# Optimization experiments

Measured on AMD Instinct MI355X. Metric: run time of the kernel, lower is better.

The kernel has to match this reference:

```python
import jax, jax.numpy as jnp
from jax import lax
import numpy as np

D_MODEL = 2048
BATCH = 2
SEQ = 4096
DEPTH = 2
DEC_BATCH = 8
DEC_SEQ = 4096

D_FF = 5632
NORM_EPS = 1e-6

ATT_GROUPS = ((128, 1), (512, 4), (2048, 16))
N_ATT_GROUPS = 3
ATT_HEADS = 4
ATT_HEAD_DIM = 128
ATT_OUT_WIDTH = ATT_HEADS * ATT_HEAD_DIM
ATT_QKV_WIDTH = N_ATT_GROUPS * ATT_OUT_WIDTH

RET_HEADS = 4
RET_DK = 128
RET_DV = 256
RET_CHUNK = 128
RET_QK_WIDTH = RET_HEADS * RET_DK
RET_V_WIDTH = RET_HEADS * RET_DV
RET_NORM_EPS = 1e-5

RWKV_HEADS = 8
RWKV_N = 64
RWKV_WIDTH = RWKV_HEADS * RWKV_N
RWKV_DECAY_RANK = 64
RWKV_A_RANK = 64
RWKV_GATE_RANK = 128
RWKV_CONV = 3
RWKV_CONV_CH = 3 * RWKV_WIDTH + 2 * RWKV_DECAY_RANK + 2 * RWKV_A_RANK + RWKV_GATE_RANK
RWKV_NORM_EPS = 64e-5

N_BRANCH = 3
IN_SPLITS = (ATT_QKV_WIDTH, ATT_QKV_WIDTH, ATT_QKV_WIDTH, RET_QK_WIDTH, RET_QK_WIDTH, RET_V_WIDTH, RET_V_WIDTH, RWKV_CONV_CH, N_BRANCH * D_MODEL)
D_IN = 15744


def _offsets(sizes):
    out, acc = [], 0
    for n in sizes[:-1]:
        acc += n
        out.append(acc)
    return out


def _rms_norm(x, gain):
    x32 = x.astype(jnp.float32)
    y = x32 * lax.rsqrt(jnp.mean(x32 * x32, axis=-1, keepdims=True) + NORM_EPS)
    return (y * gain.astype(jnp.float32)).astype(x.dtype)


def _head_norm(y, gain, eps):
    mu = jnp.mean(y, axis=-1, keepdims=True)
    var = jnp.mean(jnp.square(y - mu), axis=-1, keepdims=True)
    return (y - mu) * lax.rsqrt(var + eps) * gain.astype(jnp.float32)


def _swiglu(x, w_gate, w_up, w_down):
    return (jax.nn.silu(x @ w_gate) * (x @ w_up)) @ w_down


def _alibi_slopes():
    n = N_ATT_GROUPS * ATT_HEADS
    return jnp.asarray(np.power(np.float32(2.0), -8.0 * np.arange(1, n + 1, dtype=np.float32) / n), jnp.float32)


def _dilated_group_attention(q, k, v, window, dilation, slopes):
    b, s, h, dh = q.shape
    half = window // (2 * dilation)
    blk = half
    sub_len = s // dilation
    nb = -(-sub_len // blk)
    lp = nb * blk

    def to_phase(t):
        t = t.reshape(b, sub_len, dilation, h, dh).transpose(0, 2, 1, 3, 4)
        t = jnp.pad(t, ((0, 0), (0, 0), (0, lp - sub_len), (0, 0), (0, 0)))
        return t.reshape(b, dilation, nb, blk, h, dh)

    def band(t):
        tp = jnp.pad(t, ((0, 0), (0, 0), (1, 1), (0, 0), (0, 0), (0, 0)))
        return jnp.concatenate([tp[:, :, :-2], tp[:, :, 1:-1], tp[:, :, 2:]], axis=3)

    qb = to_phase(q)
    kband = band(to_phase(k))
    vband = band(to_phase(v))
    scores = jnp.einsum('bpnqhd,bpnkhd->bpnhqk', qb, kband, preferred_element_type=jnp.float32) * (dh ** -0.5)
    qi = jnp.arange(blk)[:, None]
    kj = jnp.arange(3 * blk)[None, :]
    rel = kj - blk - qi
    key_idx = jnp.arange(nb)[:, None, None] * blk + (kj - blk)[None]
    valid = (jnp.abs(rel)[None] <= half) & (key_idx >= 0) & (key_idx < sub_len)
    dist = (dilation * jnp.abs(rel)).astype(jnp.float32)
    bias = -slopes[:, None, None] * dist[None]
    scores = jnp.where(valid[None, None, :, None], scores + bias[None, None, None], -jnp.inf)
    lse = jax.nn.logsumexp(scores, axis=-1)
    probs = jnp.exp(scores - lse[..., None])
    out = jnp.einsum('bpnhqk,bpnkhd->bpnqhd', probs.astype(v.dtype), vband, preferred_element_type=jnp.float32)

    def from_phase(t):
        t = t.reshape((b, dilation, lp) + t.shape[4:])[:, :, :sub_len]
        t = jnp.swapaxes(t, 1, 2)
        return t.reshape((b, s) + t.shape[3:])

    return from_phase(out), from_phase(jnp.swapaxes(lse, 3, 4))


def _dilated_attention(q, k, v):
    slopes = _alibi_slopes()
    outs, lses = [], []
    for g, (window, dilation) in enumerate(ATT_GROUPS):
        o, l = _dilated_group_attention(q[:, :, g], k[:, :, g], v[:, :, g], window, dilation, slopes[g * ATT_HEADS:(g + 1) * ATT_HEADS])
        outs.append(o)
        lses.append(l)
    weights = jax.nn.softmax(jnp.stack(lses, axis=0), axis=0)
    return jnp.einsum('gbsh,gbshd->bshd', weights, jnp.stack(outs, axis=0))


def _retention(q, k, v, decay_logit):
    b, s, h, dk = q.shape
    dv = v.shape[-1]
    c = RET_CHUNK
    nc = s // c
    f32 = jnp.float32

    def both(t):
        t = t.astype(f32)
        return jnp.stack([t, t[:, ::-1]], axis=0).reshape(2, b, nc, c, h, t.shape[-1])

    qd, kd, vd = both(q), both(k * (dk ** -0.5)), both(v)
    log_g = jax.nn.log_sigmoid(decay_logit.astype(f32))
    pos = jnp.arange(c, dtype=f32)
    diff = pos[:, None] - pos[None, :]
    dmat = jnp.where(diff >= 0, jnp.exp(jnp.maximum(diff, 0.0)[None, None] * log_g[:, :, None, None]), 0.0)
    scores = jnp.einsum('zbnihd,zbnjhd->zbnhij', qd, kd) * dmat[:, None, None]
    inner = jnp.einsum('zbnhij,zbnjhe->zbnihe', scores, vd)
    zeta = jnp.exp((c - 1 - pos)[None, :, None] * log_g[:, None, :])
    xi = jnp.exp((pos + 1)[None, :, None] * log_g[:, None, :])
    chunk_kv = jnp.einsum('zbnjhd,zbnjhe,zjh->nzbhde', kd, vd, zeta)
    g_chunk = jnp.exp(c * log_g)[:, None, :, None, None]

    def step(state, kv):
        return g_chunk * state + kv, state

    _, prev = lax.scan(step, jnp.zeros((2, b, h, dk, dv), f32), chunk_kv)
    cross = jnp.einsum('zbnihd,nzbhde->zbnihe', qd, prev) * xi[:, None, None, :, :, None]
    ret = (inner + cross).reshape(2, b, s, h, dv)
    return ret[0] + ret[1][:, ::-1]


def _rwkv7(feats, p):
    b, s, _ = feats.shape
    f32 = jnp.float32
    dtype = feats.dtype
    feats = lax.conv_general_dilated(feats, p['rwkv_conv'][:, None, :].astype(dtype), window_strides=(1,), padding=((RWKV_CONV // 2, RWKV_CONV // 2),), dimension_numbers=('NWC', 'WIO', 'NWC'), feature_group_count=RWKV_CONV_CH)
    r, k, v, w_lo, a_lo, g_lo = jnp.split(feats, _offsets((RWKV_WIDTH, RWKV_WIDTH, RWKV_WIDTH, 2 * RWKV_DECAY_RANK, 2 * RWKV_A_RANK, RWKV_GATE_RANK)), axis=-1)
    w_lo = w_lo.reshape(b, s, 2, RWKV_DECAY_RANK).astype(f32)
    a_lo = a_lo.reshape(b, s, 2, RWKV_A_RANK).astype(f32)
    logw = -jax.nn.softplus(-(p['rwkv_w0'].astype(f32) + jnp.einsum('bszr,zrc->bszc', jnp.tanh(w_lo), p['rwkv_w2'].astype(f32)))) - 0.5
    decay = jnp.exp(-jnp.exp(logw))
    a = jax.nn.sigmoid(p['rwkv_a0'].astype(f32) + jnp.einsum('bszr,zrc->bszc', a_lo, p['rwkv_a2'].astype(f32)))
    g = jax.nn.sigmoid(g_lo.astype(f32)) @ p['rwkv_g2'].astype(f32)

    def heads(t):
        return t.reshape(t.shape[:-1] + (RWKV_HEADS, RWKV_N))

    k32 = k.astype(f32)
    kk = heads(k32 * p['rwkv_k_k'].astype(f32))
    kk = kk * lax.rsqrt(jnp.sum(kk * kk, axis=-1, keepdims=True) + 1e-12)
    k_dir = heads(k32[:, :, None, :] * (1.0 + (a - 1.0) * p['rwkv_k_a'].astype(f32)))
    r_h = heads(r.astype(f32))
    v_h = heads(v.astype(f32))

    def per_dir(t):
        t = jnp.transpose(t, (1, 2, 0, 3, 4))
        return jnp.stack([t[:, 0], t[::-1, 1]], axis=1)

    def shared(t):
        t = jnp.swapaxes(t, 0, 1)
        return jnp.stack([t, t[::-1]], axis=1)

    xs = (per_dir(heads(decay)), per_dir(k_dir), shared(v_h), shared(r_h), shared(kk), per_dir(heads(a)))

    def step(state, inp):
        w_t, k_t, v_t, r_t, kk_t, a_t = inp
        sa = jnp.einsum('zbhvk,zbhk->zbhv', state, -kk_t)
        state = state * w_t[..., None, :] + sa[..., :, None] * (kk_t * a_t)[..., None, :] + v_t[..., :, None] * k_t[..., None, :]
        return state, jnp.einsum('zbhvk,zbhk->zbhv', state, r_t)

    _, ys = lax.scan(step, jnp.zeros((2, b, RWKV_HEADS, RWKV_N, RWKV_N), f32), xs)
    y = jnp.swapaxes(ys[:, 0] + ys[::-1, 1], 0, 1)
    y = _head_norm(y, heads(p['rwkv_ln_w']), RWKV_NORM_EPS) + heads(p['rwkv_ln_b'].astype(f32))
    bonus = jnp.sum(r_h[:, :, None] * k_dir * p['rwkv_r_k'].astype(f32), axis=-1, keepdims=True)
    y = y + jnp.sum(bonus, axis=2) * v_h
    return (y.reshape(b, s, RWKV_WIDTH) * g).astype(dtype)


def _encoder_layer(x, p):
    b, s, _ = x.shape
    f32 = jnp.float32
    x = x + 0.5 * _swiglu(_rms_norm(x, p['ffn1_norm']), p['ffn1_w_gate'], p['ffn1_w_up'], p['ffn1_w_down'])
    u = _rms_norm(x, p['mix_norm'])
    proj = u @ p['w_in']
    aq, ak, av, rq, rk, rv, rg, cfeat, gate_logits = jnp.split(proj, _offsets(IN_SPLITS), axis=-1)
    att_shape = (b, s, N_ATT_GROUPS, ATT_HEADS, ATT_HEAD_DIM)
    y_a = _dilated_attention(aq.reshape(att_shape), ak.reshape(att_shape), av.reshape(att_shape))
    y_a = y_a.reshape(b, s, ATT_OUT_WIDTH).astype(x.dtype)
    ret = _retention(rq.reshape(b, s, RET_HEADS, RET_DK), rk.reshape(b, s, RET_HEADS, RET_DK), rv.reshape(b, s, RET_HEADS, RET_DV), p['ret_decay_logit'])
    y_b = (jax.nn.silu(rg.astype(f32)) * _head_norm(ret, p['ret_norm'], RET_NORM_EPS).reshape(b, s, RET_V_WIDTH)).astype(x.dtype)
    y_c = _rwkv7(cfeat, p)
    gates = jax.nn.sigmoid(gate_logits.reshape(b, s, N_BRANCH, D_MODEL))
    merged = (gates[:, :, 0] * (y_a @ p['w_branch_a']) + gates[:, :, 1] * (y_b @ p['w_branch_b']) + gates[:, :, 2] * (y_c @ p['w_branch_c']))
    x = x + merged @ p['w_out']
    x = x + 0.5 * _swiglu(_rms_norm(x, p['ffn2_norm']), p['ffn2_w_gate'], p['ffn2_w_up'], p['ffn2_w_down'])
    return x


def setup_inputs(seed: int = 0) -> dict:
    key = jax.random.key(seed)
    ks = iter(jax.random.split(key, 40))
    f32 = jnp.float32

    def nrm(shape, scale):
        return scale * jax.random.normal(next(ks), shape, f32)

    def gain(shape):
        return 1.0 + 0.02 * jax.random.normal(next(ks), shape, f32)

    ret_base = jnp.log(jnp.power(2.0, 5.0 + jnp.arange(RET_HEADS, dtype=f32)) - 1.0)
    conv_base = jnp.array([0.25, 0.5, 0.25], f32)[None, :, None]
# ... rest of the reference not shown
```

## Files before the change

kernel.hip:

```cpp
#include <hip/hip_runtime.h>
#include <cstdio>
#include <cstdint>

#ifndef MK_PER_PHASE_LAUNCH
#define MK_PER_PHASE_LAUNCH 0
#endif
#ifndef MK_REP_SCAN
#define MK_REP_SCAN 1
#endif
#ifndef MK_REP_ATT
#define MK_REP_ATT 1
#endif
#ifndef MK_REP_RET
#define MK_REP_RET 1
#endif
#ifndef MK_REP_EW
#define MK_REP_EW 1
#endif
#ifndef MK_REP_UP
#define MK_REP_UP 1
#endif
#ifndef MK_PROBE_RESID
#define MK_PROBE_RESID 0
#endif
// ... 451 lines not shown
    }
};
struct EpiResid {
    static constexpr bool PERM = true; static constexpr int NST = 16;
    bf16* X; const bf16* R; float scale;
    __device__ __forceinline__ void operator()(const f32x4 (&acc)[2][2][4][2], const UnitG& u, int wr, int wc, int fr, int fq) const {
        const int row0 = u.x0 * 256 + wr * 64 + fr, col0 = u.x1 * 256 + wc * 32 + 8 * fq;
        v4u xv[2][4][2];
#pragma unroll
        for (int ai = 0; ai < 2; ++ai)
#pragma unroll
            for (int m = 0; m < 4; ++m) { const bf16* rowp = R + (size_t)(row0 + ai * 128 + m * 16) * D + col0;
#pragma unroll
                for (int bj = 0; bj < 2; ++bj) xv[ai][m][bj] = *(const v4u*)(rowp + bj * 128); }
        asm volatile("" ::: "memory");
#pragma unroll
        for (int ai = 0; ai < 2; ++ai)
#pragma unroll
            for (int m = 0; m < 4; ++m) { bf16* rowp = X + (size_t)(row0 + ai * 128 + m * 16) * D + col0;
#pragma unroll
                for (int bj = 0; bj < 2; ++bj) { const f32x4 a0 = acc[ai][bj][m][0], a1 = acc[ai][bj][m][1]; const v4u r = xv[ai][m][bj]; v4u w;
                    w.x = cvt_pk_bf16(bf_lo(r.x) + a0.x * scale, bf_hi(r.x) + a0.y * scale); w.y = cvt_pk_bf16(bf_lo(r.y) + a0.z * scale, bf_hi(r.y) + a0.w * scale);
                    w.z = cvt_pk_bf16(bf_lo(r.z) + a1.x * scale, bf_hi(r.z) + a1.y * scale); w.w = cvt_pk_bf16(bf_lo(r.w) + a1.z * scale, bf_hi(r.w) + a1.w * scale);
                    *(v4u*)(rowp + bj * 128) = w; } }
        asm volatile("" ::: "memory");
    }
};
template <int KM>
struct EpiStore {
    static constexpr bool PERM = true; static constexpr int NST = 16;
    const float* b0; const float* b1; const float* dlog;
    __device__ __forceinline__ void operator()(const f32x4 (&acc)[2][2][4][2], const UnitG& u, int wr, int wc, int fr, int fq) const {
        const int row0 = wr * 64 + fr, col0 = wc * 32 + 8 * fq;
        bf16* O = (bf16*)u.O; const int kind = u.kind;
        float l2g[2] = {0.f, 0.f}, l2h[2] = {0.f, 0.f};
        if ((KM & 4) && kind == 2) {
#pragma unroll
            for (int ai = 0; ai < 2; ++ai) { const float lg = ((const GAS float*)dlog)[u.x0 + ai], lh = ((const GAS float*)dlog)[4 + u.x0 + ai];
                l2g[ai] = -__builtin_amdgcn_logf(1.0f + fexp(-lg)); l2h[ai] = -__builtin_amdgcn_logf(1.0f + fexp(-lh)); }
        }
#pragma unroll
        for (int ai = 0; ai < 2; ++ai)
#pragma unroll
            for (int m = 0; m < 4; ++m) { bf16* rowp = O + (size_t)(row0 + ai * 128 + m * 16) * u.ldo + col0;
#pragma unroll
                for (int bj = 0; bj < 2; ++bj) {
                    float v[8];
#pragma unroll
                    for (int n = 0; n < 2; ++n)
#pragma unroll
                        for (int e = 0; e < 4; ++e) v[4 * n + e] = acc[ai][bj][m][n][e];
                    v4u w;
                    if (!(KM & ~0x41) || kind == 0 || kind == 6) { }
                    else if ((KM & 2) && kind == 1) {
#pragma unroll
                        for (int e = 0; e < 8; ++e) v[e] *= 0.08838834764831845f;
                    } else if ((KM & 4) && kind == 2) {
                        float v1[8];
#pragma unroll
                        for (int e = 0; e < 8; ++e) { const int pos = (col0 + e) & 127; const float b = v[e] * 0.08838834764831845f;
                            v1[e] = b * __builtin_amdgcn_exp2f(l2h[ai] * (float)pos); v[e] = b * __builtin_amdgcn_exp2f(l2g[ai] * (float)(127 - pos)); }
                        v4u w1; w1.x = cvt_pk_bf16(v1[0], v1[1]); w1.y = cvt_pk_bf16(v1[2], v1[3]); w1.z = cvt_pk_bf16(v1[4], v1[5]); w1.w = cvt_pk_bf16(v1[6], v1[7]);
                        *(v4u*)(rowp + (size_t)512 * T + bj * 128) = w1;
                    } else if ((KM & 16) && kind == 4) {
                        const int c = u.x1 * 256 + bj * 128 + col0;
#pragma unroll
                        for (int e = 0; e < 8; ++e) { const float xx = -(v[e] + b0[c + e]); const float sp = (xx > 15.f) ? xx : __builtin_amdgcn_logf(1.0f + fexp(xx)) * 0.69314718056f; v[e] = fexp(-sp - 0.5f); }
                    } else if ((KM & 32) && kind == 5) {
                        const int c = u.x1 * 256 + bj * 128 + col0 - 1024;
#pragma unroll
                        for (int e = 0; e < 8; ++e) v[e] = fsigmoid(v[e] + b1[c + e]);
                    }
                    if ((KM & 48) && (kind == 4 || kind == 5)) { w.x = pkh2(v[0], v[1]); w.y = pkh2(v[2], v[3]); w.z = pkh2(v[4], v[5]); w.w = pkh2(v[6], v[7]); }
                    else { w.x = cvt_pk_bf16(v[0], v[1]); w.y = cvt_pk_bf16(v[2], v[3]); w.z = cvt_pk_bf16(v[4], v[5]); w.w = cvt_pk_bf16(v[6], v[7]); }
                    *(v4u*)(rowp + bj * 128) = w; } }
    }
};
struct SchedCF {
    SchedPlain P; char* O;
    __device__ __forceinline__ bool next(int i, UnitG& u) const { if (!P.next(i, u)) return false; u.O = O + ((size_t)u.x0 * 256 * 2048 + (size_t)u.x1 * 256) * 2; u.ldo = 2048; u.kind = 0; return true; }
};
struct SchedLR {
    SchedPlain P; char* EA; char* GT;
    __device__ __forceinline__ bool next(int i, UnitG& u) const {
        if (!P.next(i, u)) return false;
        if (u.x1 < 8) { u.O = EA + ((size_t)u.x0 * 256 * 2048 + (size_t)u.x1 * 256) * 2; u.ldo = 2048; u.kind = u.x1 < 4 ? 4 : 5; }
        else { u.O = GT + ((size_t)u.x0 * 256 * 512 + (size_t)(u.x1 - 8) * 256) * 2; u.ldo = 512; u.kind = 6; }
        { const int sl = u.x1 < 4 ? 0 : (u.x1 < 8 ? 1 : 2); u.A += sl * 256; u.B += sl * 256; u.K = 128; }
        return true;
    }
};
__device__ __forceinline__ int panel_tok0(int pn, int d) { const int n0 = pn * 256, seq = n0 >> 12, within = n0 & 4095, Lg = SEQ / d, p = within / Lg, s0 = within % Lg; return seq * SEQ + s0 * d + p; }
struct SchedAtt {
    const char* XN; const char* wt; char* ar; int G, c;
    __device__ __forceinline__ bool next(int i, UnitG& u) const {
        const int L = i * G + c; if (L >= 3840) return false;
        u.K = D; u.x0 = 0; u.x1 = 0;
        if (L < 2880) {
            const char* W = wt + WO_ATT;
            const int g = L / 960, rem = L % 960, d = (g == 0) ? 1 : (g == 1 ? 4 : 16);
            if (rem < 640) {
                int pm, pn; pg8::tile_map(rem, 160, 4, pm, pn);
                const int t0 = panel_tok0(pm, d);
                u.A = XN + (size_t)t0 * D * 2; u.lda = d * D;
                const int isk = pn >> 1, ct = pn & 1;
                u.B = W + (size_t)(isk * 1536 + g * 512 + ct * 256) * D * 2; u.ldb = D;
                u.O = ar + (isk ? AR_KA : AR_QA) + ((size_t)g * T * 512 + (size_t)pm * 256 * 512 + ct * 256) * 2; u.ldo = 512; u.kind = isk ? 0 : 1;
            } else {
                int pm, pn; pg8::tile_map(rem - 640, 2, 160, pm, pn);
                const int t0 = panel_tok0(pn, d);
                u.A = W + (size_t)(3072 + g * 512 + pm * 256) * D * 2; u.lda = D;
                u.B = XN + (size_t)t0 * D * 2; u.ldb = d * D;
                u.O = ar + AR_VTA + ((size_t)g * 512 * T + (size_t)pm * 256 * T + (size_t)pn * 256) * 2; u.ldo = T; u.kind = 0;
            }
        } else if (L < 3520) {
            const char* W = wt + WO_RET;
            int pm, pn; pg8::tile_map(L - 2880, 160, 4, pm, pn);
            u.A = XN + (size_t)pm * 256 * D * 2; u.lda = D; u.ldb = D; u.ldo = 512;
            if (pn < 2) { u.B = W + (size_t)(pn * 256) * D * 2; u.O = ar + AR_RQ + ((size_t)pm * 256 * 512 + pn * 256) * 2; u.kind = 0; }
            else { u.B = W + (size_t)(512 + (pn - 2) * 256) * D * 2; u.O = ar + AR_RK + ((size_t)pm * 256 * 512 + (pn - 2) * 256) * 2; u.kind = 1; }
        } else {
            const char* W = wt + WO_RET;
            int pm, pn; pg8::tile_map(L - 3520, 2, 160, pm, pn);
            u.B = XN + (size_t)pn * 256 * D * 2; u.ldb = D; u.lda = D; u.ldo = T;
            u.A = W + (size_t)(512 + pm * 256) * D * 2; u.O = ar + AR_RKT + ((size_t)(pm * 256) * T + (size_t)pn * 256) * 2; u.kind = 2; u.x0 = 2 * pm;
        }
        return true;
    }
};
struct SchedRet {
    const char* XN; const char* W; char* ar; int G, c;
    __device__ __forceinline__ bool next(int i, UnitG& u) const {
        const int L = i * G + c; if (L >= 1280) return false;
        u.K = D; u.x0 = 0; u.x1 = 0; u.kind = 0; u.lda = D; u.ldb = D;
        if (L < 640) {
            int pm, pn; pg8::tile_map(L, 4, 160, pm, pn);
            u.A = W + (size_t)(1024 + pm * 256) * D * 2; u.B = XN + (size_t)pn * 256 * D * 2;
            u.O = ar + AR_RVT + ((size_t)pm * 256 * T + (size_t)pn * 256) * 2; u.ldo = T;
        } else {
            int pm, pn; pg8::tile_map(L - 640, 160, 4, pm, pn);
            u.A = XN + (size_t)pm * 256 * D * 2; u.B = W + (size_t)(2048 + pn * 256) * D * 2;
            u.O = ar + AR_RG + ((size_t)pm * 256 * 1024 + pn * 256) * 2; u.ldo = 1024;
        }
        return true;
    }
};
struct SchedMerge {
    const char* XN; const char* ar; const char* wt; int G, c;
    __device__ __forceinline__ bool next(int i, UnitG& u) const {
        const int L = (i / 6) * G + c, su = i % 6; if (L >= 1280) return false;
        int pm, pn; pg8::tile_map(L, 160, 8, pm, pn);
        u.x0 = pm; u.x1 = pn; u.kind = su; u.O = nullptr; u.ldo = 0;
        const int b = su >> 1;
        if (su & 1) { u.A = XN + (size_t)pm * 256 * D * 2; u.lda = D; u.K = D; u.B = wt + WO_GATE + (size_t)(b * 2048 + pn * 256) * D * 2; u.ldb = D; }
        else {
            const int kb = 512 << (b == 1 ? 1 : 0);
            const size_t yoff = (size_t)((b + 1) % 3) * (40 * MiB);
            const size_t woff = WO_BA + (size_t)(2 * b + 2 * (b >> 1)) * MiB;
            u.A = ar + yoff + (size_t)pm * 256 * kb * 2; u.lda = kb; u.K = kb;
            u.B = wt + woff + (size_t)pn * 256 * kb * 2; u.ldb = kb;
        }
        return true;
    }
};
static_assert(AR_YA == 40 * MiB && AR_YB == 80 * MiB && AR_YC == 0 && WO_BB == WO_BA + 2 * MiB && WO_BC == WO_BA + 6 * MiB, "SchedMerge offsets");
struct EpiMerge {
// ... 474 lines not shown
        { const v4u p = *(const v4u*)(YSB + (size_t)t * 512 + c0), q = *(const v4u*)(YSB + ((size_t)T + t) * 512 + c0);
#pragma unroll
          for (int i = 0; i < 4; ++i) { y[2 * i] = bf_lo(p[i]) + bf_lo(q[i]); y[2 * i + 1] = bf_hi(p[i]) + bf_hi(q[i]); } }
#else
        { const f32x4 p0 = *(const f32x4*)(YS + (size_t)t * 512 + c0), p1 = *(const f32x4*)(YS + (size_t)t * 512 + c0 + 4);
          const f32x4 q0 = *(const f32x4*)(YS + ((size_t)T + t) * 512 + c0), q1 = *(const f32x4*)(YS + ((size_t)T + t) * 512 + c0 + 4);
          y[0] = p0.x + q0.x; y[1] = p0.y + q0.y; y[2] = p0.z + q0.z; y[3] = p0.w + q0.w; y[4] = p1.x + q1.x; y[5] = p1.y + q1.y; y[6] = p1.z + q1.z; y[7] = p1.w + q1.w; }
#endif
        const v4u rr = *(const v4u*)(RK + (size_t)t * 2048 + c0), kk = *(const v4u*)(RK + (size_t)t * 2048 + 512 + c0), vv = *(const v4u*)(RK + (size_t)t * 2048 + 1024 + c0);
        const v4u a0 = *(const v4u*)(EA + (size_t)t * 2048 + 1024 + c0), a1 = *(const v4u*)(EA + (size_t)t * 2048 + 1536 + c0);
        const v4u gg = *(const v4u*)(GT + (size_t)t * 512 + c0);
        float r[8], k[8], v[8], aa0[8], aa1[8], g[8];
#pragma unroll
        for (int q = 0; q < 4; ++q) { r[2 * q] = h_lo(rr[q]); r[2 * q + 1] = h_hi(rr[q]); k[2 * q] = h_lo(kk[q]); k[2 * q + 1] = h_hi(kk[q]); v[2 * q] = h_lo(vv[q]); v[2 * q + 1] = h_hi(vv[q]);
            aa0[2 * q] = h_lo(a0[q]); aa0[2 * q + 1] = h_hi(a0[q]); aa1[2 * q] = h_lo(a1[q]); aa1[2 * q + 1] = h_hi(a1[q]); g[2 * q] = bf_lo(gg[q]); g[2 * q + 1] = bf_hi(gg[q]); }
        float s = 0.f, bon = 0.f;
#pragma unroll
        for (int e = 0; e < 8; ++e) { s += y[e]; const float kaa = k_a[c0 + e]; bon += r[e] * k[e] * r_k[c0 + e] * ((1.0f + (aa0[e] - 1.0f) * kaa) + (1.0f + (aa1[e] - 1.0f) * kaa)); }
        s += shfl_xor_(s, 1); s += shfl_xor_(s, 2); s += shfl_xor_(s, 4);
        bon += shfl_xor_(bon, 1); bon += shfl_xor_(bon, 2); bon += shfl_xor_(bon, 4);
        const float mu = s * (1.0f / 64.0f); float q2 = 0.f;
#pragma unroll
        for (int e = 0; e < 8; ++e) { const float d_ = y[e] - mu; q2 += d_ * d_; }
        q2 += shfl_xor_(q2, 1); q2 += shfl_xor_(q2, 2); q2 += shfl_xor_(q2, 4);
        const float rstd = 1.0f / sqrtf(q2 * (1.0f / 64.0f) + 64e-5f);
        float o[8];
#pragma unroll
        for (int e = 0; e < 8; ++e) o[e] = (((y[e] - mu) * rstd) * ln_w[c0 + e] + ln_b[c0 + e] + bon * v[e]) * g[e];
        v4u w; w.x = pk2(o[0], o[1]); w.y = pk2(o[2], o[3]); w.z = pk2(o[4], o[5]); w.w = pk2(o[6], o[7]);
        *(v4u*)(YC + (size_t)t * 512 + c0) = w;
    }
}

__device__ __forceinline__ void phase_attn(const Frame& F, const Args& a) {
    const bf16* QA = (const bf16*)(F.ws + WS_AR + AR_QA); const bf16* KA = (const bf16*)(F.ws + WS_AR + AR_KA); const bf16* VTA = (const bf16*)(F.ws + WS_AR + AR_VTA);
    bf16* OA = (bf16*)(F.ws + WS_AR + AR_OA); float* LSE = (float*)(F.ws + WS_AR + AR_LSE);
    constexpr int PLD = 336;
    LAS unsigned char* Pw = F.lds + RING_OFF + F.wave * (32 * PLD);
    const int lane = F.lane, li = lane & 31, hh = lane >> 5;
    for (int w = F.gw; w < 15360; w += F.NGW) {
        const int h = w & 3, pq = (w >> 2) & 127, rest = w >> 9, seq = rest % 10, g = rest / 10;
        const int d = (g == 0) ? 1 : (g == 1 ? 4 : 16), Lg = SEQ / d, nqb = Lg / 32, p = pq / nqb, qb = pq % nqb;
        const size_t base = (size_t)seq * SEQ + (size_t)p * Lg;
        const float slope = __builtin_amdgcn_exp2f(-8.0f * (float)(g * 4 + h + 1) / 12.0f) * (float)d;
        const bf16* Qg = QA + (size_t)g * T * 512; const bf16* Kg = KA + (size_t)g * T * 512; const bf16* Vg = VTA + (size_t)g * 512 * T;
        f32x16 x[5]; bool tv[5]; int sc_[5];
#pragma unroll
        for (int kt = 0; kt < 5; ++kt) { const int s_t = 32 * qb - 64 + 32 * kt; tv[kt] = (s_t >= 0) && (s_t < Lg); sc_[kt] = tv[kt] ? s_t : 32 * qb;
#pragma unroll
            for (int e = 0; e < 16; ++e) x[kt][e] = 0.f; }
        { bf16x8 ka[8], kb[8];
          { bf16x8 qf[8];
#pragma unroll
            for (int ks = 0; ks < 8; ++ks) qf[ks] = *(const bf16x8*)(Qg + (base + 32 * qb + li) * 512 + h * 128 + 16 * ks + 8 * hh);
#pragma unroll
            for (int ks = 0; ks < 8; ++ks) *(LAS bf16x8*)(Pw + li * PLD + (16 * ks + 8 * hh) * 2) = qf[ks]; }
#pragma unroll
          for (int ks = 0; ks < 8; ++ks) { ka[ks] = *(const bf16x8*)(Kg + (base + sc_[0] + li) * 512 + h * 128 + 16 * ks + 8 * hh); kb[ks] = *(const bf16x8*)(Kg + (base + sc_[1] + li) * 512 + h * 128 + 16 * ks + 8 * hh); }
          asm volatile("" ::: "memory");
          LDS_WAIT(); asm volatile("" ::: "memory");
#pragma unroll
          for (int ks = 0; ks < 8; ++ks) { const bf16x8 q = *(const LAS bf16x8*)(Pw + li * PLD + (16 * ks + 8 * hh) * 2); x[0] = MFMA32(ka[ks], q, x[0]); x[1] = MFMA32(kb[ks], q, x[1]); }
#pragma unroll
          for (int ks = 0; ks < 8; ++ks) { ka[ks] = *(const bf16x8*)(Kg + (base + sc_[2] + li) * 512 + h * 128 + 16 * ks + 8 * hh); kb[ks] = *(const bf16x8*)(Kg + (base + sc_[3] + li) * 512 + h * 128 + 16 * ks + 8 * hh); }
          asm volatile("" ::: "memory");
#pragma unroll
          for (int ks = 0; ks < 8; ++ks) { const bf16x8 q = *(const LAS bf16x8*)(Pw + li * PLD + (16 * ks + 8 * hh) * 2); x[2] = MFMA32(ka[ks], q, x[2]); x[3] = MFMA32(kb[ks], q, x[3]); }
#pragma unroll
          for (int ks = 0; ks < 8; ++ks) ka[ks] = *(const bf16x8*)(Kg + (base + sc_[4] + li) * 512 + h * 128 + 16 * ks + 8 * hh);
          asm volatile("" ::: "memory");
#pragma unroll
          for (int ks = 0; ks < 8; ++ks) { const bf16x8 q = *(const LAS bf16x8*)(Pw + li * PLD + (16 * ks + 8 * hh) * 2); x[4] = MFMA32(ka[ks], q, x[4]); }
          LDS_WAIT(); asm volatile("" ::: "memory");
        }
#define ATT_VLOAD(VF, dt_) do { _Pragma("unroll") for (int kt = 0; kt < 5; ++kt) _Pragma("unroll") for (int k2 = 0; k2 < 2; ++k2) \
            VF[kt][k2] = *(const bf16x8*)(Vg + (size_t)(h * 128 + (dt_) * 32 + li) * T + base + sc_[kt] + 16 * k2 + 8 * hh); } while (0)
        bf16x8 vfA[5][2], vfB[5][2];
        ATT_VLOAD(vfA, 0); asm volatile("" ::: "memory");
        float mx = -1e30f;
#pragma unroll
        for (int kt = 0; kt < 5; ++kt)
#pragma unroll
            for (int e = 0; e < 16; ++e) { const int j = (e & 3) + 8 * (e >> 2) + 4 * hh; const int rel = 32 * kt - 64 + j - li; const int ar = rel < 0 ? -rel : rel;
                const bool ok = tv[kt] && ar <= 64; const float sv = ok ? (x[kt][e] - slope * (float)ar) : -1e30f; x[kt][e] = sv; mx = fmaxf(mx, sv); }
        mx = fmaxf(mx, shfl_xor_(mx, 32));
        float sum = 0.f;
#pragma unroll
        for (int kt = 0; kt < 5; ++kt)
#pragma unroll
            for (int e = 0; e < 16; ++e) { const float pv = (x[kt][e] > -1e29f) ? fexp(x[kt][e] - mx) : 0.f; x[kt][e] = pv; sum += pv; }
        sum += shfl_xor_(sum, 32);
        const float inv = 1.0f / sum;
        if (hh == 0) { const size_t tok = (size_t)seq * SEQ + (size_t)(32 * qb + li) * d + p; LSE[((size_t)g * T + tok) * 4 + h] = mx + __builtin_amdgcn_logf(sum) * 0.69314718056f; }
#pragma unroll
        for (int kt = 0; kt < 5; ++kt)
#pragma unroll
            for (int q4 = 0; q4 < 4; ++q4) { v2u pw; pw.x = cvt_pk_bf16(x[kt][4 * q4] * inv, x[kt][4 * q4 + 1] * inv); pw.y = cvt_pk_bf16(x[kt][4 * q4 + 2] * inv, x[kt][4 * q4 + 3] * inv);
                *(LAS v2u*)(Pw + li * PLD + (kt * 32 + 8 * q4 + 4 * hh) * 2) = pw; }
        LDS_WAIT(); asm volatile("" ::: "memory");
#define ATT_PV(VF, dt_) do { f32x16 o; _Pragma("unroll") for (int e = 0; e < 16; ++e) o[e] = 0.f; \
            _Pragma("unroll") for (int kt = 0; kt < 5; ++kt) _Pragma("unroll") for (int k2 = 0; k2 < 2; ++k2) { const bf16x8 pf = *(const LAS bf16x8*)(Pw + li * PLD + (kt * 32 + 16 * k2 + 8 * hh) * 2); o = MFMA32(pf, VF[kt][k2], o); } \
            _Pragma("unroll") for (int e = 0; e < 16; ++e) { const int i = (e & 3) + 8 * (e >> 2) + 4 * hh; const size_t tok = (size_t)seq * SEQ + (size_t)(32 * qb + i) * d + p; \
                OA[((size_t)g * T + tok) * 512 + h * 128 + (dt_) * 32 + li] = (bf16)f2bf(o[e]); } } while (0)
        ATT_VLOAD(vfB, 1); asm volatile("" ::: "memory"); ATT_PV(vfA, 0);
        ATT_VLOAD(vfA, 2); asm volatile("" ::: "memory"); ATT_PV(vfB, 1);
        ATT_VLOAD(vfB, 3); asm volatile("" ::: "memory"); ATT_PV(vfA, 2);
        ATT_PV(vfB, 3);
#undef ATT_PV
#undef ATT_VLOAD
        LDS_WAIT(); asm volatile("" ::: "memory");
    }
}
__device__ __forceinline__ void phase_attn_post(const Frame& F, const Args& a) {
    const bf16* OA = (const bf16*)(F.ws + WS_AR + AR_OA); const float* LSE = (const float*)(F.ws + WS_AR + AR_LSE); bf16* YA = (bf16*)(F.ws + WS_AR + AR_YA);
    const int lane = F.lane, c0 = 8 * lane, h = lane >> 4;
    for (int t = F.gw; t < T; t += F.NGW) {
        const float l0 = LSE[((size_t)0 * T + t) * 4 + h], l1 = LSE[((size_t)1 * T + t) * 4 + h], l2 = LSE[((size_t)2 * T + t) * 4 + h];
        const float m = fmaxf(l0, fmaxf(l1, l2)); float w0 = fexp(l0 - m), w1 = fexp(l1 - m), w2 = fexp(l2 - m); const float inv = 1.0f / (w0 + w1 + w2); w0 *= inv; w1 *= inv; w2 *= inv;
        const v4u o0 = *(const v4u*)(OA + ((size_t)0 * T + t) * 512 + c0), o1 = *(const v4u*)(OA + ((size_t)1 * T + t) * 512 + c0), o2 = *(const v4u*)(OA + ((size_t)2 * T + t) * 512 + c0);
        v4u w;
#pragma unroll
        for (int q = 0; q < 4; ++q) w[q] = pk2(w0 * bf_lo(o0[q]) + w1 * bf_lo(o1[q]) + w2 * bf_lo(o2[q]), w0 * bf_hi(o0[q]) + w1 * bf_hi(o1[q]) + w2 * bf_hi(o2[q]));
        *(v4u*)(YA + (size_t)t * 512 + c0) = w;
    }
}

__device__ __forceinline__ void phase_ret_kv(const Frame& F) {
    const bf16* RKT = (const bf16*)(F.ws + WS_AR + AR_RKT); const bf16* RVT = (const bf16*)(F.ws + WS_AR + AR_RVT); bf16* SB = (bf16*)(F.ws + WS_AR + AR_SB);
    const int lane = F.lane, li = lane & 31, hh = lane >> 5, w = F.wave;
    for (int it = F.bid; it < 1280; it += F.G) {
        const int n = it & 31, h = (it >> 5) & 3, seq = it >> 7; const size_t tok0 = (size_t)seq * SEQ + 128 * n;
        const bf16* vrow = RVT + (size_t)(h * 256 + 32 * w + li) * T + tok0 + 8 * hh;
        bf16x8 vf[8];
#pragma unroll
        for (int ks = 0; ks < 8; ++ks) vf[ks] = *(const bf16x8*)(vrow + 16 * ks);
        bf16* sbase = SB + ((size_t)((seq * 4 + h) * 32 + n) * 256 + 32 * w) * 256;
#pragma unroll 1
        for (int t4 = 0; t4 < 4; ++t4) {
            const int z = t4 >> 1, dk0 = 2 * (t4 & 1);
            const bf16* krow = RKT + (size_t)(z * 512 + h * 128 + 32 * dk0 + li) * T + tok0 + 8 * hh;
            bf16x8 kfa[8], kfb[8];
#pragma unroll
            for (int ks = 0; ks < 8; ++ks) { kfa[ks] = *(const bf16x8*)(krow + 16 * ks); kfb[ks] = *(const bf16x8*)(krow + (size_t)32 * T + 16 * ks); }
            asm volatile("" ::: "memory");
            f32x16 acc0, acc1;
#pragma unroll
            for (int e = 0; e < 16; ++e) { acc0[e] = 0.f; acc1[e] = 0.f; }
#pragma unroll
            for (int ks = 0; ks < 8; ++ks) { acc0 = MFMA32(vf[ks], kfa[ks], acc0); acc1 = MFMA32(vf[ks], kfb[ks], acc1); }
#pragma unroll
            for (int e = 0; e < 16; ++e) { const int dv = (e & 3) + 8 * (e >> 2) + 4 * hh; sbase[(size_t)dv * 256 + z * 128 + 32 * dk0 + li] = (bf16)f2bf(acc0[e]); sbase[(size_t)dv * 256 + z * 128 + 32 * dk0 + 32 + li] = (bf16)f2bf(acc1[e]); }
        }
    }
}
__device__ __forceinline__ void phase_ret_prefix(const Frame& F, const Args& a, int l) {
    bf16* SB = (bf16*)(F.ws + WS_AR + AR_SB); const float* dlog = a.in[F.z + 8] + (size_t)l * 8;
    const int gt = F.bid * NTHR + F.tid, NGT = F.G * NTHR;
    for (int i = gt; i < 40 * 8192; i += NGT) {
        const int p = i >> 13, v = i & 8191, h = p & 3, z = (v >> 4) & 1;
        const float lg = dlog[z * 4 + h]; const float g = __builtin_amdgcn_exp2f(-__builtin_amdgcn_logf(1.0f + fexp(-lg)) * 128.0f);
        bf16* base = SB + (size_t)p * 32 * 65536 + (size_t)v * 8;
        float carry[8];
// ... 205 lines not shown
                    SchedPlain S{(const char*)(ar + AR_H), (const char*)(f ? WTH + WO_DN2 : wt + WO_DN1), FF, FF, FF, mc / 256, 8, F.G, c, MK_WGM_DN};
                    { const bool lastf = (l == DEPTH - 1 && f == 1);
                        EpiResid E{(lastf ? (bf16*)(ar + AR_XF) : X) + (size_t)r0 * D, X + (size_t)r0 * D, 0.5f};
                    pg8::gemm_phase<EpiResid, SchedPlain>(ring, S, E, F.tid); }
                }
                PH_END;
            }
            if (f == 0) {
                if (PH_ON) { PH_FRAME; phase_norm(F, X, args.in[z_ + 6] + (size_t)l * D, XN); }
                PH_END;
#if (MK_MIXER & 1)
                PH_REP(1) { if (PH_ON) { PH_FRAME;
                    SchedCF S{SchedPlain{(const char*)XN, (const char*)(WTH + WO_CF), D, D, D, 160, 8, F.G, c, 8}, (char*)(ar + AR_CF)};
                    EpiStore<1> E{nullptr, nullptr, nullptr};
                    pg8::gemm_phase<EpiStore<1>, SchedCF>(ring, S, E, F.tid);
                } PH_REPBAR(1); }
                PH_END;
                if (PH_ON) { PH_FRAME; phase_rwkv_pre(F, args, l); }
                PH_END;
                if (PH_ON) { PH_FRAME;
                    SchedLR S{SchedPlain{(const char*)(ar + AR_LR), (const char*)(WTH + WO_LR), 384, 384, 384, 160, 10, F.G, c, 8}, (char*)(ar + AR_EA), (char*)(ar + AR_GT)};
                    EpiStore<0x70> E{args.in[z_ + 11] + (size_t)l * 1024, args.in[z_ + 13] + (size_t)l * 1024, nullptr};
                    pg8::gemm_phase<EpiStore<0x70>, SchedLR>(ring, S, E, F.tid);
                }
                PH_END;
#if MK_CHUNKED && MK_FUSED_RWKV
                if (PH_ON) { PH_FRAME; phase_rwkv_fused(F, args, l);
                    if (F.bid >= 160) {
                        Frame F2 = F; F2.bid = F.bid - 160; F2.G = F.G - 160; F2.gw = F2.bid * NWAVES + F.wave; F2.NGW = F2.G * NWAVES;
                        phase_wconv(F2, args, l, wt, wt, 2);
                        if (l + 1 < DEPTH) phase_wconv(F2, args, l + 1, wt, wt, 1); } }
                PH_END;
#elif MK_CHUNKED
#pragma nounroll
                for (int seg = 0; seg < RW_NSEG; ++seg) {
                    if (PH_ON) { PH_FRAME; phase_rwkv_prep(F, args, l, seg); }
                    PH_END;
                    if (PH_ON) { PH_FRAME; phase_rwkv_cscan(F, seg); }
                    PH_END;
                }
#else
                if (PH_ON) { PH_FRAME; phase_rwkv_scan(F, args, l); }
                PH_END;
#endif
                if (PH_ON) { PH_FRAME; phase_rwkv_post(F, args, l); }
                PH_END;
#else
                if (PH_ON) { PH_FRAME; phase_zero(F, ar + AR_YC, (size_t)T * 512 * 2); }
                PH_END;
#endif
#if (MK_MIXER & 2)
                PH_REP(2) { if (PH_ON) { PH_FRAME;
                    SchedAtt S{(const char*)XN, (const char*)WTH, (char*)ar, F.G, c};
                    EpiStore<7> E{nullptr, nullptr, args.in[z_ + 8] + (size_t)l * 8};
                    pg8::gemm_phase<EpiStore<7>, SchedAtt>(ring, S, E, F.tid);
                } PH_REPBAR(2); }
                PH_END;
                if (PH_ON) { PH_FRAME; phase_attn(F, args); }
                PH_END;
#if !(MK_MIXER & 4)
                if (PH_ON) { PH_FRAME; phase_attn_post(F, args); }
                PH_END;
#endif
#else
                if (PH_ON) { PH_FRAME; phase_zero(F, ar + AR_YA, (size_t)T * 512 * 2); }
                PH_END;
#endif
#if (MK_MIXER & 4)
                PH_REP(3) { if (PH_ON) { PH_FRAME;
#if (MK_MIXER & 2)
                    if (rep_ == 0) phase_attn_post(F, args);
                    __syncthreads();
#endif
                    SchedRet S{(const char*)XN, (const char*)(WTH + WO_RET), (char*)ar, F.G, c};
                    EpiStore<1> E{nullptr, nullptr, nullptr};
                    pg8::gemm_phase<EpiStore<1>, SchedRet>(ring, S, E, F.tid);
                } PH_REPBAR(3); }
                PH_END;
                if (PH_ON) { PH_FRAME; phase_ret_state(F, args, l); }
                PH_END;
                if (PH_ON) { PH_FRAME; phase_ret_out(F, args, l); }
                PH_END;
#else
                if (PH_ON) { PH_FRAME; phase_zero(F, ar + AR_YB, (size_t)T * 1024 * 2); }
                PH_END;
#endif
                PH_REP(4) { if (PH_ON) { PH_FRAME;
                    SchedMerge S{(const char*)XN, (const char*)ar, (const char*)WTH, F.G, c};
                    v4u* scr = (v4u*)(ar + AR_SCR) + (size_t)F.bid * 2 * 16 * NTHR;
                    EpiMerge E{scr, scr + 16 * NTHR, (bf16*)(ar + AR_MG)};
                    pg8::gemm_phase<EpiMerge, SchedMerge>(ring, S, E, F.tid);
                } PH_REPBAR(4); }
                PH_END;
                if (PH_ON) { PH_FRAME;
                    SchedPlain S{(const char*)(ar + AR_MG), (const char*)(WTH + WO_OUT), D, D, D, 160, 8, F.G, c, 8};
                    { EpiResid E{X, X, 1.0f};
                    pg8::gemm_phase<EpiResid, SchedPlain>(ring, S, E, F.tid); }
                }
                PH_END;
            }
        }
    }
    if (PH_ON) { PH_FRAME; phase_final_norm(F, (const bf16*)(ar + AR_XF), args.in[z_ + 29], (float*)(GAS float*)ld_karg64(240)); }
    ++pc;
#undef PH_ON
#undef PH_END
#undef PH_FRAME
}
// ... 35 lines not shown
```

Before: 17.48 ms.

## Store attention Q/K/V in MFMA-fragment-tiled layout for coalesced loads

```diff
diff --git a/kernel.hip b/kernel.hip
--- a/kernel.hip
+++ b/kernel.hip
@@ -527,7 +527,7 @@
                         for (int e = 0; e < 4; ++e) v[4 * n + e] = acc[ai][bj][m][n][e];
                     v4u w;
                     if (!(KM & ~0x41) || kind == 0 || kind == 6) { }
-                    else if ((KM & 2) && kind == 1) {
+                    else if ((KM & 0x82) && (kind == 1 || kind == 7)) {
 #pragma unroll
                         for (int e = 0; e < 8; ++e) v[e] *= 0.08838834764831845f;
                     } else if ((KM & 4) && kind == 2) {
@@ -548,7 +548,12 @@
                     }
                     if ((KM & 48) && (kind == 4 || kind == 5)) { w.x = pkh2(v[0], v[1]); w.y = pkh2(v[2], v[3]); w.z = pkh2(v[4], v[5]); w.w = pkh2(v[6], v[7]); }
                     else { w.x = cvt_pk_bf16(v[0], v[1]); w.y = cvt_pk_bf16(v[2], v[3]); w.z = cvt_pk_bf16(v[4], v[5]); w.w = cvt_pk_bf16(v[6], v[7]); }
-                    *(v4u*)(rowp + bj * 128) = w; } }
+                    bf16* dst = rowp + bj * 128;
+                    if ((KM & 0x180) && (kind == 7 || kind == 8))
+                        dst = O + ((size_t)(((u.x0 + 2 * wr + 4 * ai + (m >> 1)) * 4 + u.x1 + bj) * 8 + 2 * wc + (fq >> 1)) * 512 + (((fq & 1) * 32 + (m & 1) * 16 + fr) * 8));
+                    else if ((KM & 0x200) && kind == 9)
+                        dst = O + ((size_t)((((2 * u.x0 + ai) * 4 + 2 * wr + (m >> 1)) * (T / 32) + u.x1 + 4 * bj + wc) * 2 + (fq >> 1)) * 512 + (((fq & 1) * 32 + (m & 1) * 16 + fr) * 8));
+                    *(v4u*)dst = w; } }
     }
 };
 struct SchedCF {
@@ -580,13 +585,13 @@
                 u.A = XN + (size_t)t0 * D * 2; u.lda = d * D;
                 const int isk = pn >> 1, ct = pn & 1;
                 u.B = W + (size_t)(isk * 1536 + g * 512 + ct * 256) * D * 2; u.ldb = D;
-                u.O = ar + (isk ? AR_KA : AR_QA) + ((size_t)g * T * 512 + (size_t)pm * 256 * 512 + ct * 256) * 2; u.ldo = 512; u.kind = isk ? 0 : 1;
+                u.O = ar + (isk ? AR_KA : AR_QA) + (size_t)g * T * 512 * 2; u.ldo = 512; u.kind = isk ? 8 : 7; u.x0 = 8 * pm; u.x1 = 2 * ct;
             } else {
                 int pm, pn; pg8::tile_map(rem - 640, 2, 160, pm, pn);
                 const int t0 = panel_tok0(pn, d);
                 u.A = W + (size_t)(3072 + g * 512 + pm * 256) * D * 2; u.lda = D;
                 u.B = XN + (size_t)t0 * D * 2; u.ldb = d * D;
-                u.O = ar + AR_VTA + ((size_t)g * 512 * T + (size_t)pm * 256 * T + (size_t)pn * 256) * 2; u.ldo = T; u.kind = 0;
+                u.O = ar + AR_VTA + (size_t)g * 512 * T * 2; u.ldo = T; u.kind = 9; u.x0 = pm; u.x1 = 8 * pn;
             }
         } else if (L < 3520) {
             const char* W = wt + WO_RET;
@@ -1167,31 +1172,27 @@
         { bf16x8 ka[8], kb[8];
           { bf16x8 qf[8];
 #pragma unroll
-            for (int ks = 0; ks < 8; ++ks) qf[ks] = *(const bf16x8*)(Qg + (base + 32 * qb + li) * 512 + h * 128 + 16 * ks + 8 * hh);
+            for (int ks = 0; ks < 8; ++ks) qf[ks] = *(const bf16x8*)(Qg + ((((base + 32 * qb) >> 5) * 4 + h) * 8 + ks) * 512 + lane * 8);
 #pragma unroll
             for (int ks = 0; ks < 8; ++ks) *(LAS bf16x8*)(Pw + li * PLD + (16 * ks + 8 * hh) * 2) = qf[ks]; }
 #pragma unroll
-          for (int ks = 0; ks < 8; ++ks) { ka[ks] = *(const bf16x8*)(Kg + (base + sc_[0] + li) * 512 + h * 128 + 16 * ks + 8 * hh); kb[ks] = *(const bf16x8*)(Kg + (base + sc_[1] + li) * 512 + h * 128 + 16 * ks + 8 * hh); }
+          for (int ks = 0; ks < 8; ++ks) { ka[ks] = *(const bf16x8*)(Kg + ((((base + sc_[0]) >> 5) * 4 + h) * 8 + ks) * 512 + lane * 8); kb[ks] = *(const bf16x8*)(Kg + ((((base + sc_[1]) >> 5) * 4 + h) * 8 + ks) * 512 + lane * 8); }
           asm volatile("" ::: "memory");
           LDS_WAIT(); asm volatile("" ::: "memory");
 #pragma unroll
           for (int ks = 0; ks < 8; ++ks) { const bf16x8 q = *(const LAS bf16x8*)(Pw + li * PLD + (16 * ks + 8 * hh) * 2); x[0] = MFMA32(ka[ks], q, x[0]); x[1] = MFMA32(kb[ks], q, x[1]); }
 #pragma unroll
-          for (int ks = 0; ks < 8; ++ks) { ka[ks] = *(const bf16x8*)(Kg + (base + sc_[2] + li) * 512 + h * 128 + 16 * ks + 8 * hh); kb[ks] = *(const bf16x8*)(Kg + (base + sc_[3] + li) * 512 + h * 128 + 16 * ks + 8 * hh); }
+          for (int ks = 0; ks < 8; ++ks) { ka[ks] = *(const bf16x8*)(Kg + ((((base + sc_[2]) >> 5) * 4 + h) * 8 + ks) * 512 + lane * 8); kb[ks] = *(const bf16x8*)(Kg + ((((base + sc_[3]) >> 5) * 4 + h) * 8 + ks) * 512 + lane * 8); }
           asm volatile("" ::: "memory");
 #pragma unroll
           for (int ks = 0; ks < 8; ++ks) { const bf16x8 q = *(const LAS bf16x8*)(Pw + li * PLD + (16 * ks + 8 * hh) * 2); x[2] = MFMA32(ka[ks], q, x[2]); x[3] = MFMA32(kb[ks], q, x[3]); }
 #pragma unroll
-          for (int ks = 0; ks < 8; ++ks) ka[ks] = *(const bf16x8*)(Kg + (base + sc_[4] + li) * 512 + h * 128 + 16 * ks + 8 * hh);
+          for (int ks = 0; ks < 8; ++ks) ka[ks] = *(const bf16x8*)(Kg + ((((base + sc_[4]) >> 5) * 4 + h) * 8 + ks) * 512 + lane * 8);
           asm volatile("" ::: "memory");
 #pragma unroll
           for (int ks = 0; ks < 8; ++ks) { const bf16x8 q = *(const LAS bf16x8*)(Pw + li * PLD + (16 * ks + 8 * hh) * 2); x[4] = MFMA32(ka[ks], q, x[4]); }
           LDS_WAIT(); asm volatile("" ::: "memory");
         }
-#define ATT_VLOAD(VF, dt_) do { _Pragma("unroll") for (int kt = 0; kt < 5; ++kt) _Pragma("unroll") for (int k2 = 0; k2 < 2; ++k2) \
-            VF[kt][k2] = *(const bf16x8*)(Vg + (size_t)(h * 128 + (dt_) * 32 + li) * T + base + sc_[kt] + 16 * k2 + 8 * hh); } while (0)
-        bf16x8 vfA[5][2], vfB[5][2];
-        ATT_VLOAD(vfA, 0); asm volatile("" ::: "memory");
         float mx = -1e30f;
 #pragma unroll
         for (int kt = 0; kt < 5; ++kt)
@@ -1213,16 +1214,25 @@
             for (int q4 = 0; q4 < 4; ++q4) { v2u pw; pw.x = cvt_pk_bf16(x[kt][4 * q4] * inv, x[kt][4 * q4 + 1] * inv); pw.y = cvt_pk_bf16(x[kt][4 * q4 + 2] * inv, x[kt][4 * q4 + 3] * inv);
                 *(LAS v2u*)(Pw + li * PLD + (kt * 32 + 8 * q4 + 4 * hh) * 2) = pw; }
         LDS_WAIT(); asm volatile("" ::: "memory");
-#define ATT_PV(VF, dt_) do { f32x16 o; _Pragma("unroll") for (int e = 0; e < 16; ++e) o[e] = 0.f; \
-            _Pragma("unroll") for (int kt = 0; kt < 5; ++kt) _Pragma("unroll") for (int k2 = 0; k2 < 2; ++k2) { const bf16x8 pf = *(const LAS bf16x8*)(Pw + li * PLD + (kt * 32 + 16 * k2 + 8 * hh) * 2); o = MFMA32(pf, VF[kt][k2], o); } \
-            _Pragma("unroll") for (int e = 0; e < 16; ++e) { const int i = (e & 3) + 8 * (e >> 2) + 4 * hh; const size_t tok = (size_t)seq * SEQ + (size_t)(32 * qb + i) * d + p; \
-                OA[((size_t)g * T + tok) * 512 + h * 128 + (dt_) * 32 + li] = (bf16)f2bf(o[e]); } } while (0)
-        ATT_VLOAD(vfB, 1); asm volatile("" ::: "memory"); ATT_PV(vfA, 0);
-        ATT_VLOAD(vfA, 2); asm volatile("" ::: "memory"); ATT_PV(vfB, 1);
-        ATT_VLOAD(vfB, 3); asm volatile("" ::: "memory"); ATT_PV(vfA, 2);
-        ATT_PV(vfB, 3);
-#undef ATT_PV
-#undef ATT_VLOAD
+#pragma unroll
+        for (int dt = 0; dt < 4; ++dt) {
+            bf16x8 vf[5][2];
+#pragma unroll
+            for (int kt = 0; kt < 5; ++kt)
+#pragma unroll
+                for (int k2 = 0; k2 < 2; ++k2) vf[kt][k2] = *(const bf16x8*)(Vg + ((((size_t)(h * 4 + dt) * (T / 32) + ((base + sc_[kt]) >> 5)) * 2 + k2) * 512 + lane * 8));
+            asm volatile("" ::: "memory");
+            f32x16 o;
+#pragma unroll
+            for (int e = 0; e < 16; ++e) o[e] = 0.f;
+#pragma unroll
+            for (int kt = 0; kt < 5; ++kt)
+#pragma unroll
+                for (int k2 = 0; k2 < 2; ++k2) { const bf16x8 pf = *(const LAS bf16x8*)(Pw + li * PLD + (kt * 32 + 16 * k2 + 8 * hh) * 2); o = MFMA32(pf, vf[kt][k2], o); }
+#pragma unroll
+            for (int e = 0; e < 16; ++e) { const int i = (e & 3) + 8 * (e >> 2) + 4 * hh; const size_t tok = (size_t)seq * SEQ + (size_t)(32 * qb + i) * d + p;
+                OA[((size_t)g * T + tok) * 512 + h * 128 + dt * 32 + li] = (bf16)f2bf(o[e]); }
+        }
         LDS_WAIT(); asm volatile("" ::: "memory");
     }
 }
@@ -1534,8 +1544,8 @@
 #if (MK_MIXER & 2)
                 PH_REP(2) { if (PH_ON) { PH_FRAME;
                     SchedAtt S{(const char*)XN, (const char*)WTH, (char*)ar, F.G, c};
-                    EpiStore<7> E{nullptr, nullptr, args.in[z_ + 8] + (size_t)l * 8};
-                    pg8::gemm_phase<EpiStore<7>, SchedAtt>(ring, S, E, F.tid);
+                    EpiStore<0x387> E{nullptr, nullptr, args.in[z_ + 8] + (size_t)l * 8};
+                    pg8::gemm_phase<EpiStore<0x387>, SchedAtt>(ring, S, E, F.tid);
                 } PH_REPBAR(2); }
                 PH_END;
                 if (PH_ON) { PH_FRAME; phase_attn(F, args); }
```

Result: no change. 17.42 ms, median of 2 (-0.4%).
